# Kernel tuning notes

Measured on AMD Instinct MI355X. Metric: run time of the kernel, lower is better.

## Reference

```python
"""Hybrid chunk-causal streaming-encoder trunk (4 layers).

Even layers: differential attention (A) and an RG-LRU recurrence (B) run as
parallel head groups. They share one combined input projection and one output
projection, and their outputs are concatenated. Odd layers: chunked gMLP
spatial gating (C). Every layer is followed by a squared-ReLU MLP. All
sub-layers are RMSNorm pre-norm with plain residual adds, and there is one
final RMSNorm. No positional encoding is added anywhere.

Input  x: (BATCH, SEQ, D_MODEL) float32
Output  : (BATCH, SEQ, D_MODEL)
"""
import math
import jax, jax.numpy as jnp
from jax import lax

D_MODEL = 1024
BATCH = 8
SEQ = 4096
DEPTH = 4

CHUNK = 64
Q_BLOCK = 128
N_EVEN = (DEPTH + 1) // 2
N_ODD = DEPTH // 2
DIFF_HEADS = 4
DIFF_HEAD_DIM = 64
DIFF_V_DIM = 2 * DIFF_HEAD_DIM
DIFF_WIDTH = DIFF_HEADS * DIFF_V_DIM
LRU_WIDTH = 512
LRU_BLOCKS = 8
LRU_BLOCK_DIM = LRU_WIDTH // LRU_BLOCKS
LRU_C = 8.0
CONV_WIDTH = 4
AB_IN = 3 * DIFF_WIDTH + 2 * LRU_WIDTH
AB_OUT = DIFF_WIDTH + LRU_WIDTH
SGU_WIDTH = D_MODEL
SGU_GROUPS = 8
SGU_GROUP_DIM = SGU_WIDTH // SGU_GROUPS
SGU_BLOCK = 128
D_FF = 4 * D_MODEL
EPS = 1e-6


def rms_norm(x, g):
    xf = x.astype(jnp.float32)
    y = xf * lax.rsqrt(jnp.mean(xf * xf, axis=-1, keepdims=True) + EPS)
    return (y * g.astype(jnp.float32)).astype(x.dtype)


def layer_norm(x, g, b):
    xf = x.astype(jnp.float32)
    mu = jnp.mean(xf, axis=-1, keepdims=True)
    var = jnp.mean(jnp.square(xf - mu), axis=-1, keepdims=True)
    y = (xf - mu) * lax.rsqrt(var + EPS)
    return (y * g.astype(jnp.float32) + b.astype(jnp.float32)).astype(x.dtype)


def diff_attention(q, k, v, lam, lam_init, subln_g):
    b, s, _ = q.shape
    nb = s // Q_BLOCK
    qb = q.reshape(b, nb, Q_BLOCK, DIFF_HEADS, 2, DIFF_HEAD_DIM).swapaxes(0, 1)
    k = k.reshape(b, s, DIFF_HEADS, 2, DIFF_HEAD_DIM)
    v = v.reshape(b, s, DIFF_HEADS, DIFF_V_DIM)
    scale = DIFF_HEAD_DIM ** -0.5
    k_chunk = jnp.arange(s) // CHUNK

    def block(args):
        q_blk, i = args
        scores = jnp.einsum('bqhmd,bkhmd->bhmqk', q_blk, k).astype(jnp.float32) * scale
        q_chunk = (i * Q_BLOCK + jnp.arange(Q_BLOCK)) // CHUNK
        mask = k_chunk[None, :] <= q_chunk[:, None]
        probs = jax.nn.softmax(jnp.where(mask, scores, -jnp.inf), axis=-1)
        w = probs[:, :, 0] - lam * probs[:, :, 1]
        return jnp.einsum('bhqk,bkhv->bqhv', w.astype(v.dtype), v)

    out = lax.map(block, (qb, jnp.arange(nb)))
    out = out.swapaxes(0, 1).reshape(b, s, DIFF_HEADS, DIFF_V_DIM)
    out = rms_norm(out, subln_g) * (1.0 - lam_init)
    return out.reshape(b, s, DIFF_WIDTH)


def rg_lru_branch(xb, gate, conv_w, conv_b, wa, ba, wx, bx, lam):
    c = xb.shape[-1]
    xc = lax.conv_general_dilated(
        xb, conv_w[:, None, :].astype(xb.dtype), window_strides=(1,),
        padding=[(CONV_WIDTH - 1, 0)], dimension_numbers=('NWC', 'WIO', 'NWC'),
        feature_group_count=c) + conv_b
    b, s, _ = xc.shape
    xh = xc.reshape(b, s, LRU_BLOCKS, LRU_BLOCK_DIM)
    r = jax.nn.sigmoid(jnp.einsum('bshi,hij->bshj', xh, wa).reshape(b, s, c) + ba)
    i = jax.nn.sigmoid(jnp.einsum('bshi,hij->bshj', xh, wx).reshape(b, s, c) + bx)
    log_a = -LRU_C * r.astype(jnp.float32) * jax.nn.softplus(-lam.astype(jnp.float32))
    a = jnp.exp(log_a)
    bt = jnp.sqrt(-jnp.expm1(2.0 * log_a)) * (i * xc).astype(jnp.float32)

    def combine(left, right):
        a1, b1 = left
        a2, b2 = right
        return a1 * a2, a2 * b1 + b2

    _, h = lax.associative_scan(combine, (a, bt), axis=1)
    return jax.nn.gelu(gate) * h.astype(xb.dtype)


def spatial_gating(z, ln_g, ln_b, w_s, b_s):
    u, v = jnp.split(z, 2, axis=-1)
    v = layer_norm(v, ln_g, ln_b)
    b, s, _ = v.shape
    vb = v.reshape(b, s // SGU_BLOCK, SGU_BLOCK, SGU_GROUPS, SGU_GROUP_DIM)
    pos_chunk = jnp.arange(SGU_BLOCK) // CHUNK
    mask = pos_chunk[None, :] <= pos_chunk[:, None]
    w = jnp.where(mask[None], w_s, 0)
    mixed = jnp.einsum('gpq,bnqgc->bnpgc', w, vb) + b_s.T[None, None, :, :, None]
    return u * mixed.reshape(b, s, SGU_WIDTH)


def setup_inputs(seed: int = 0) -> dict:
    key = jax.random.key(seed)
    ks = iter(jax.random.split(key, 40))

    def nrm(shape, scale):
        return jax.random.normal(next(ks), shape, jnp.float32) * scale

    x = nrm((BATCH, SEQ, D_MODEL), 1.0)
    norm_mix = 1.0 + nrm((DEPTH, D_MODEL), 0.02)
    norm_ffn = 1.0 + nrm((DEPTH, D_MODEL), 0.02)
    norm_final = 1.0 + nrm((D_MODEL,), 0.02)
    ab_w_in = nrm((N_EVEN, D_MODEL, AB_IN), D_MODEL ** -0.5)
    diff_lq1 = nrm((N_EVEN, DIFF_HEAD_DIM), 0.1)
    diff_lk1 = nrm((N_EVEN, DIFF_HEAD_DIM), 0.1)
    diff_lq2 = nrm((N_EVEN, DIFF_HEAD_DIM), 0.1)
    diff_lk2 = nrm((N_EVEN, DIFF_HEAD_DIM), 0.1)
    diff_subln = 1.0 + nrm((N_EVEN, DIFF_V_DIM), 0.02)
    lru_conv_w = nrm((N_EVEN, CONV_WIDTH, LRU_WIDTH), CONV_WIDTH ** -0.5)
    lru_conv_b = nrm((N_EVEN, LRU_WIDTH), 0.01)
    lru_wa = nrm((N_EVEN, LRU_BLOCKS, LRU_BLOCK_DIM, LRU_BLOCK_DIM), LRU_BLOCK_DIM ** -0.5)
    lru_ba = nrm((N_EVEN, LRU_WIDTH), 0.01)
    lru_wx = nrm((N_EVEN, LRU_BLOCKS, LRU_BLOCK_DIM, LRU_BLOCK_DIM), LRU_BLOCK_DIM ** -0.5)
    lru_bx = nrm((N_EVEN, LRU_WIDTH), 0.01)
    a0 = jax.random.uniform(next(ks), (N_EVEN, LRU_WIDTH), jnp.float32, 0.9, 0.999)
    s0 = a0 ** (1.0 / LRU_C)
    lru_lambda = jnp.log(s0) - jnp.log1p(-s0)
    ab_w_out = nrm((N_EVEN, AB_OUT, D_MODEL), AB_OUT ** -0.5)
    c_w_in = nrm((N_ODD, D_MODEL, 2 * SGU_WIDTH), D_MODEL ** -0.5)
    c_ln_g = 1.0 + nrm((N_ODD, SGU_WIDTH), 0.02)
    c_ln_b = nrm((N_ODD, SGU_WIDTH), 0.01)
    c_w_s = nrm((N_ODD, SGU_GROUPS, SGU_BLOCK, SGU_BLOCK), SGU_BLOCK ** -0.5)
    c_b_s = 1.0 + nrm((N_ODD, SGU_GROUPS, SGU_BLOCK), 0.01)
    c_w_out = nrm((N_ODD, SGU_WIDTH, D_MODEL), SGU_WIDTH ** -0.5)
    ffn_w1 = nrm((DEPTH, D_MODEL, D_FF), D_MODEL ** -0.5)
    ffn_w2 = nrm((DEPTH, D_FF, D_MODEL), D_FF ** -0.5)
    return {'x': x, 'norm_mix': norm_mix, 'norm_ffn': norm_ffn, 'norm_final': norm_final,
            'ab_w_in': ab_w_in, 'diff_lq1': diff_lq1, 'diff_lk1': diff_lk1,
            'diff_lq2': diff_lq2, 'diff_lk2': diff_lk2, 'diff_subln': diff_subln,
            'lru_conv_w': lru_conv_w, 'lru_conv_b': lru_conv_b, 'lru_wa': lru_wa,
            'lru_ba': lru_ba, 'lru_wx': lru_wx, 'lru_bx': lru_bx, 'lru_lambda': lru_lambda,
            'ab_w_out': ab_w_out, 'c_w_in': c_w_in, 'c_ln_g': c_ln_g, 'c_ln_b': c_ln_b,
            'c_w_s': c_w_s, 'c_b_s': c_b_s, 'c_w_out': c_w_out,
            'ffn_w1': ffn_w1, 'ffn_w2': ffn_w2}


def reference(x, norm_mix, norm_ffn, norm_final, ab_w_in, diff_lq1, diff_lk1,
              diff_lq2, diff_lk2, diff_subln, lru_conv_w, lru_conv_b, lru_wa,
              lru_ba, lru_wx, lru_bx, lru_lambda, ab_w_out, c_w_in, c_ln_g, c_ln_b,
              c_w_s, c_b_s, c_w_out, ffn_w1, ffn_w2):
    splits = [DIFF_WIDTH, 2 * DIFF_WIDTH, 3 * DIFF_WIDTH, 3 * DIFF_WIDTH + LRU_WIDTH]
    for layer in range(DEPTH):
        h = rms_norm(x, norm_mix[layer])
        if layer % 2 == 0:
            e = layer // 2
            proj = h @ ab_w_in[e]
            q, k, v, xb, gate = jnp.split(proj, splits, axis=-1)
            lam_init = 0.8 - 0.6 * math.exp(-0.3 * layer)
            lam = (jnp.exp(jnp.sum(diff_lq1[e].astype(jnp.float32) * diff_lk1[e].astype(jnp.float32)))
                   - jnp.exp(jnp.sum(diff_lq2[e].astype(jnp.float32) * diff_lk2[e].astype(jnp.float32)))
                   + lam_init)
            ya = diff_attention(q, k, v, lam, lam_init, diff_subln[e])
            yb = rg_lru_branch(xb, gate, lru_conv_w[e], lru_conv_b[e], lru_wa[e], lru_ba[e],
                               lru_wx[e], lru_bx[e], lru_lambda[e])
            mix = jnp.concatenate([ya, yb], axis=-1) @ ab_w_out[e]
        else:
            o = layer // 2
            z = jax.nn.gelu(h @ c_w_in[o])
            mix = spatial_gating(z, c_ln_g[o], c_ln_b[o], c_w_s[o], c_b_s[o]) @ c_w_out[o]
        x = x + mix
        h = rms_norm(x, norm_ffn[layer])
        x = x + jnp.square(jax.nn.relu(h @ ffn_w1[layer])) @ ffn_w2[layer]
    return rms_norm(x, norm_final)
```

## Files before the change

kernel.hip:

```cpp
#include <hip/hip_runtime.h>
#include <hip/hip_cooperative_groups.h>
#include <cstdio>
#include <cstdint>
namespace cg = cooperative_groups;
namespace pg8 {
#define PG8_LAS __attribute__((address_space(3)))
typedef unsigned short bf16_t;
typedef short bf16x8 __attribute__((ext_vector_type(8)));
typedef float f32x4 __attribute__((ext_vector_type(4)));
typedef unsigned u32x4 __attribute__((ext_vector_type(4)));
constexpr int BM = 256, BK = 64, HALF = 128, HTB = HALF * BK * 2  , STAGE_BYTES = 8 * HTB, NXCD = 8, WGM = 8;

__host__ __device__ __forceinline__ int lds_byte(int r, int c) { const int st = (r >> 4) * 2 + (c >> 5), rr = r & 15, cc = c & 31, ob = rr * 64 + cc * 2; return st * 1024 + (ob ^ (((ob >> 9) & 1) << 5)); }
__host__ __device__ __forceinline__ void stage_rc(int b, int& R, int& C) { const int st = b / 1024, sb = b % 1024, swz = sb ^ (((sb >> 9) & 1) << 5); R = (st >> 1) * 16 + swz / 64; C = (st & 1) * 32 + (swz % 64) / 2; }
__host__ __device__ __forceinline__ int perm32(int rho) { const int n = rho >> 4, i = rho & 15; return 8 * (i >> 2) + 4 * n + (i & 3); }

struct Unit { int pm, pn, ui; };
struct Gemm { const bf16_t* A; const bf16_t* Bt; int M, N, K; };

struct StaticOrder {
    int nM, nN, nwg, G, c;
    __host__ __device__ void init(int M, int N, int G_, int c_) { nM = M / BM; nN = N / BM; nwg = nM * nN; G = G_; c = c_; }
    __host__ __device__ bool next(int i, Unit& u) const {
        const long L = (long)i * G + c; if (L >= nwg) return false;
// ... 224 lines not shown
#pragma unroll
        for (int a = 0; a < 2; ++a)
#pragma unroll
            for (int b = 0; b < 2; ++b)
#pragma unroll
                for (int m = 0; m < 4; ++m)
#pragma unroll
                    for (int n = 0; n < 2; ++n) acc[a][b][m][n] = (f32x4){0.f, 0.f, 0.f, 0.f};
        cur = nxt; cA = nA; cB = nB; ++ui;
        if constexpr (ALIGN_EPI) { if (wr == 1) PG8_BAR; }
    }
    PG8_WAIT_V(0);
    if constexpr (!ALIGN_EPI) { if (wr == 0) PG8_BAR; }
    PG8_BAR;
    if constexpr (Epi::AFTER_DRAIN) { E.fused(acc, cur, wr, wc, fr, fq, lds, wid, lane); S.done(cur); }
#undef PG8_SA
#undef PG8_SB
#undef PG8_STAGE
#undef PG8_LDA
#undef PG8_LDB
#undef PG8_MMA
#undef PG8_WAIT_V
#undef PG8_WAIT_L
#undef PG8_BAR
#undef PG8_SCHED
}
}
#define LAS __attribute__((address_space(3)))
typedef unsigned short bf16_t;
typedef short bf16x8 __attribute__((ext_vector_type(8)));
typedef float f32x4 __attribute__((ext_vector_type(4)));
typedef float f32x16 __attribute__((ext_vector_type(16)));
typedef unsigned u32x4 __attribute__((ext_vector_type(4)));
typedef unsigned u32x2 __attribute__((ext_vector_type(2)));
typedef float f32x2 __attribute__((ext_vector_type(2)));
using pg8::cvtpk; using pg8::gelu_tanh; using pg8::RMS_EPS;
constexpr int NB = 8, SEQ = 4096, DM = 1024, MTOK = NB * SEQ, DFF = 4096;
constexpr int PROJ_LD = 2048;
constexpr float QK_C2 = 0.125f * 1.4426950408889634f;
constexpr size_t MiB = 1u << 20;
constexpr size_t WS_CTL = 0;
constexpr size_t WS_PART = 1 * MiB;
constexpr size_t WS_LNS = 3 * MiB;
constexpr size_t WS_SMALL = 7 * MiB;
constexpr size_t SM_LRUW = 0;
constexpr size_t SM_WS = 256 * 1024;
constexpr size_t SM_LAM = 768 * 1024;
constexpr size_t WS_WIN = 8 * MiB;
constexpr size_t WS_WOUT = 18 * MiB;
constexpr size_t WS_CIN = 22 * MiB;
constexpr size_t WS_COUT = 30 * MiB;
constexpr size_t WS_W1 = 34 * MiB;
constexpr size_t WS_W2 = 66 * MiB;
constexpr size_t WS_XB = 98 * MiB;
constexpr size_t WS_Y = 162 * MiB;
constexpr size_t WS_H = 226 * MiB;
constexpr size_t WS_VT = WS_H + 128 * MiB;
constexpr size_t WS_END = 482 * MiB;
constexpr int LDS_BYTES = 147456;
constexpr int LDS_CTL = 146432;
constexpr int N_LRU_UNITS = 64, N_ATT_UNITS = NB * 4 * 32;

struct Params { const float* in[26]; float* out; unsigned char* ws; };

__device__ __forceinline__ float bf2f(unsigned short b) { return __uint_as_float((unsigned)b << 16); }
__device__ __forceinline__ float wave_sum(float v) {
#pragma unroll
    for (int o = 1; o < 64; o <<= 1) v += __shfl_xor(v, o);
    return v;
}
__device__ __forceinline__ float xhalf_max(float v) { auto rr = __builtin_amdgcn_permlane32_swap(__float_as_uint(v), __float_as_uint(v), false, false); return fmaxf(__uint_as_float(rr[0]), __uint_as_float(rr[1])); }
__device__ __forceinline__ float xhalf_sum(float v) { auto rr = __builtin_amdgcn_permlane32_swap(__float_as_uint(v), __float_as_uint(v), false, false); return __uint_as_float(rr[0]) + __uint_as_float(rr[1]); }
__device__ __forceinline__ float max3f(float a, float b, float c) { float r; asm("v_max3_f32 %0, %1, %2, %3" : "=v"(r) : "v"(a), "v"(b), "v"(c)); return r; }
__device__ __forceinline__ int crow(int i, int h) { return (i & 3) + 8 * (i >> 2) + 4 * h; }
#define MFMA32(a, b, c) __builtin_amdgcn_mfma_f32_32x32x16_bf16((a), (b), (c), 0, 0, 0)
#define WG_BAR() __syncthreads()

#define XB_TMO      128
#define XB_XCNT(j)  (256  + 64 * (j))
#define XB_XSUB(j)  (1280 + 64 * (j))
#define XB_XGEN(j)  (2304 + 64 * (j))
#define XB_TOP      3328
#define XB_TOPGEN   3392
#define XCD_BAR_WORDS 3456
#define XB_SPIN_CAP (1u << 23)

__device__ __forceinline__ unsigned xb_ld(unsigned* p)              { return __hip_atomic_load(p, __ATOMIC_RELAXED, __HIP_MEMORY_SCOPE_AGENT); }
__device__ __forceinline__ unsigned xb_add(unsigned* p, unsigned v) { return __hip_atomic_fetch_add(p, v, __ATOMIC_RELAXED, __HIP_MEMORY_SCOPE_AGENT); }
__device__ __forceinline__ unsigned xb_xcc_id() { return (unsigned)__builtin_amdgcn_s_getreg((3 << 11) | 20) & 0xFu; }
#define XB_SPIN(cond, bar) do { unsigned _sp = 0; while (cond) { __builtin_amdgcn_s_sleep(1); \
    if ((++_sp & 255u) == 0u) { if (xb_ld(&(bar)[XB_TMO])) break; if (_sp > XB_SPIN_CAP) { atomicAdd(&(bar)[XB_TMO], 1u); break; } } } } while (0)

struct XcdBarrier {
    unsigned* bar; unsigned x;
    volatile LAS unsigned* st;
};

__device__ __forceinline__ XcdBarrier xcd_barrier_post(unsigned* bar, volatile LAS unsigned* st) {
    XcdBarrier b; b.bar = bar; b.x = xb_xcc_id(); b.st = st;
    if (threadIdx.x == 0) (void)xb_add(&bar[XB_XCNT(b.x)], 1u);
    return b;
}
__device__ __forceinline__ void xcd_barrier_complete(unsigned* bar, unsigned x, unsigned& nloc, unsigned& nx) {
    const unsigned G = gridDim.x * gridDim.y * gridDim.z;
    unsigned sum, cnt, mine, sp = 0u;
    for (;;) {
        sum = 0u; cnt = 0u; mine = 0u;
#pragma unroll
        for (unsigned j = 0; j < 16; ++j) { const unsigned c = xb_ld(&bar[XB_XCNT(j)]); sum += c; cnt += (c > 0u) ? 1u : 0u; mine = (j == x) ? c : mine; }
        if (sum == G) break;
        __builtin_amdgcn_s_sleep(1);
        if ((++sp & 255u) == 0u) { if (xb_ld(&bar[XB_TMO])) break; if (sp > XB_SPIN_CAP) { atomicAdd(&bar[XB_TMO], 1u); break; } }
    }
    nloc = mine > 0u ? mine : 1u; nx = cnt > 0u ? cnt : 1u;
}

__device__ __forceinline__ void xcd_barrier(const XcdBarrier& b) {
    asm volatile("s_waitcnt vmcnt(0)" ::: "memory");
    __syncthreads();
    if (threadIdx.x == 0) {
        unsigned* bar = b.bar;
        __builtin_amdgcn_s_waitcnt(0);
        unsigned nloc = b.st[0], nx = b.st[1];
        if (nloc == 0u) { xcd_barrier_complete(bar, b.x, nloc, nx); b.st[0] = nloc; b.st[1] = nx; }
        const unsigned old = xb_add(&bar[XB_XSUB(b.x)], 1u);
        const unsigned gen = old / nloc;
        if (old + 1u == (gen + 1u) * nloc) {
            __builtin_amdgcn_fence(__ATOMIC_RELEASE, "agent");
            asm volatile("s_waitcnt vmcnt(0)" ::: "memory");
            const unsigned og = xb_add(&bar[XB_TOP], 1u);
            const unsigned tg = og / nx;
            if (og + 1u == (tg + 1u) * nx) xb_add(&bar[XB_TOPGEN], 1u);
            else XB_SPIN(xb_ld(&bar[XB_TOPGEN]) == tg, bar);
            __builtin_amdgcn_fence(__ATOMIC_ACQUIRE, "agent");
            xb_add(&bar[XB_XGEN(b.x)], 1u);
            asm volatile("s_waitcnt vmcnt(0)" ::: "memory");
        } else {
            XB_SPIN(xb_ld(&bar[XB_XGEN(b.x)]) == gen, bar);
            __builtin_amdgcn_fence(__ATOMIC_ACQUIRE, "agent");
            asm volatile("s_waitcnt vmcnt(0)" ::: "memory");
        }
    }
    __syncthreads();
}

constexpr int CW_BAR = 16384;

struct P0Item { const float* W; bf16_t* WT; const float* gain; int K, N, k0, n0, r0; float cs; };
__device__ __forceinline__ P0Item p0_decode(const Params& P, unsigned char* ws, int it) {
    constexpr int I_WIN = 16 * 80, I_WOUT = 16 * 32, I_CIN = 16 * 64, I_COUT = 16 * 32, I_W1 = 16 * 128, I_W2 = 64 * 32;
    constexpr int T0 = 2 * I_WIN, T1 = T0 + 2 * I_WOUT, T2 = T1 + 2 * I_CIN, T3 = T2 + 2 * I_COUT, T4 = T3 + 4 * I_W1;
    P0Item d; int mode = 0, item;
    if (it < T0) { const int e = it / I_WIN; item = it % I_WIN; d.W = P.in[4] + (size_t)e * 1024 * 2560; d.K = 1024; d.N = 2560; d.WT = (bf16_t*)(ws + WS_WIN) + (size_t)e * 2560 * 1024; d.gain = P.in[1] + (2 * e) * 1024; mode = 1; }
    else if (it < T1) { const int e = (it - T0) / I_WOUT; item = (it - T0) % I_WOUT; d.W = P.in[17] + (size_t)e * 1024 * 1024; d.K = 1024; d.N = 1024; d.WT = (bf16_t*)(ws + WS_WOUT) + (size_t)e * 1024 * 1024; d.gain = nullptr; }
    else if (it < T2) { const int o = (it - T1) / I_CIN; item = (it - T1) % I_CIN; d.W = P.in[18] + (size_t)o * 1024 * 2048; d.K = 1024; d.N = 2048; d.WT = (bf16_t*)(ws + WS_CIN) + (size_t)o * 2048 * 1024; d.gain = P.in[1] + (2 * o + 1) * 1024; }
    else if (it < T3) { const int o = (it - T2) / I_COUT; item = (it - T2) % I_COUT; d.W = P.in[23] + (size_t)o * 1024 * 1024; d.K = 1024; d.N = 1024; d.WT = (bf16_t*)(ws + WS_COUT) + (size_t)o * 1024 * 1024; d.gain = nullptr; }
    else if (it < T4) { const int l = (it - T3) / I_W1; item = (it - T3) % I_W1; d.W = P.in[24] + (size_t)l * 1024 * 4096; d.K = 1024; d.N = 4096; d.WT = (bf16_t*)(ws + WS_W1) + (size_t)l * 4096 * 1024; d.gain = P.in[2] + l * 1024; }
    else { const int l = (it - T4) / I_W2; item = (it - T4) % I_W2; d.W = P.in[25] + (size_t)l * 4096 * 1024; d.K = 4096; d.N = 1024; d.WT = (bf16_t*)(ws + WS_W2) + (size_t)l * 1024 * 4096; d.gain = nullptr; }
    const int nblk = d.N / 32, kb = item / nblk, nb = item % nblk; d.k0 = 64 * kb; d.n0 = 32 * nb; d.cs = 1.0f; d.r0 = d.n0;
    if (mode == 1) { if (d.n0 < 512) d.cs = QK_C2; d.r0 = (d.n0 < 1024) ? d.n0 : ((d.n0 < 1536) ? d.n0 + 1024 : d.n0 - 512); }
    return d;
}
__device__ __forceinline__ void p0_load(const P0Item& d, int lane, f32x4 (&v)[8], float (&g)[8]) {
#pragma unroll
    for (int i = 0; i < 8; ++i) { const int kk = 8 * i + (lane >> 3), c4 = lane & 7;
        v[i] = __builtin_nontemporal_load((const f32x4*)(d.W + (size_t)(d.k0 + kk) * d.N + d.n0 + 4 * c4));
        g[i] = d.gain ? d.gain[d.k0 + kk] * d.cs : d.cs; }
}
__device__ __forceinline__ void p0_store(const P0Item& d, int lane, const f32x4 (&v)[8], const float (&g)[8], LAS float* scr) {
#pragma unroll
    for (int i = 0; i < 8; ++i) { const int kk = 8 * i + (lane >> 3), c4 = lane & 7;
        scr[kk * 33 + 4 * c4 + 0] = v[i][0] * g[i]; scr[kk * 33 + 4 * c4 + 1] = v[i][1] * g[i]; scr[kk * 33 + 4 * c4 + 2] = v[i][2] * g[i]; scr[kk * 33 + 4 * c4 + 3] = v[i][3] * g[i]; }
    asm volatile("s_waitcnt lgkmcnt(0)" ::: "memory");
    const int c = lane & 7;
#pragma unroll
    for (int j = 0; j < 4; ++j) { const int n = (lane >> 3) + 8 * j; const LAS float* s = scr + (8 * c) * 33 + n;
        u32x4 o; o.x = cvtpk(s[0 * 33], s[1 * 33]); o.y = cvtpk(s[2 * 33], s[3 * 33]); o.z = cvtpk(s[4 * 33], s[5 * 33]); o.w = cvtpk(s[6 * 33], s[7 * 33]);
        __builtin_nontemporal_store(o, (u32x4*)(d.WT + (size_t)(d.r0 + n) * d.K + d.k0 + 8 * c)); }
    asm volatile("s_waitcnt lgkmcnt(0)" ::: "memory");
}
__device__ __forceinline__ void prologue_phase(const Params& P, LAS unsigned char* lds) {
    int tid_ = threadIdx.x; asm volatile("" : "+v"(tid_));
    const int tid = tid_, lane = tid & 63, wave = tid >> 6;
    const int gw = blockIdx.x * 8 + wave, NGW = gridDim.x * 8;
    const int gt = blockIdx.x * 512 + tid, NGT = gridDim.x * 512;
    unsigned char* ws = P.ws;
    if (gt < 64) ((unsigned*)(ws + WS_CTL))[gt] = 0u;
    if (gt < XCD_BAR_WORDS) ((unsigned*)(ws + WS_CTL))[CW_BAR + gt] = 0u;
    if (blockIdx.x == 0 && wave < 2) {
        const int e = wave;
        const float a = wave_sum(P.in[5][e * 64 + lane] * P.in[6][e * 64 + lane]);
        const float b = wave_sum(P.in[7][e * 64 + lane] * P.in[8][e * 64 + lane]);
        const float lam_init = (e == 0) ? 0.2f : (0.8f - 0.6f * 0.54881163609f);
        if (lane == 0) ((float*)(ws + WS_SMALL + SM_LAM))[e] = expf(a) - expf(b) + lam_init;
    }
    {
        bf16_t* dst = (bf16_t*)(ws + WS_SMALL + SM_LRUW);
        for (int t = gt; t < 2 * 2 * 8 * 4096; t += NGT) {
            const int i = t & 63, j = (t >> 6) & 63, h = (t >> 12) & 7, mat = (t >> 15) & 1, e = t >> 16;
            const float v = P.in[mat ? 14 : 12][((size_t)(e * 8 + h) * 64 + i) * 64 + j];
            dst[t] = (bf16_t)(cvtpk(v * -1.4426950408889634f, 0.f) & 0xffffu);
        }
    }
    {
        bf16_t* dst = (bf16_t*)(ws + WS_SMALL + SM_WS);
        for (int t = gt; t < 2 * 8 * 128 * 128; t += NGT) {
            const int q = t & 127, p = (t >> 7) & 127;
            const float v = ((q >> 6) <= (p >> 6)) ? P.in[21][t] : 0.f;
            dst[t] = (bf16_t)(cvtpk(v, 0.f) & 0xffffu);
        }
    }
    {
        LAS float* scr = (LAS float*)(lds + wave * 16384);
        constexpr int NITEMS = 2 * 16 * 80 + 2 * 16 * 32 + 2 * 16 * 64 + 2 * 16 * 32 + 4 * 16 * 128 + 4 * 64 * 32;
        int it = gw; P0Item d; f32x4 v[8]; float g[8];
        if (it < NITEMS) { d = p0_decode(P, ws, it); p0_load(d, lane, v, g); }
        while (it < NITEMS) {
            const int itn = it + NGW; P0Item dn = d; f32x4 vn[8]; float gn[8];
#pragma unroll
            for (int i = 0; i < 8; ++i) { vn[i] = v[i]; gn[i] = g[i]; }
            if (itn < NITEMS) { dn = p0_decode(P, ws, itn); p0_load(dn, lane, vn, gn); }
// ... 123 lines not shown
            AT_PVQ(0); AT_EXPQ(s0, 8, 1); AT_MIX();
            AT_PVQ(1); AT_EXPQ(s1, 0, 2); AT_MIX();
            AT_PVQ(2); AT_EXPQ(s1, 8, 3); AT_MIX();
            AT_PVQ(3);
#undef AT_EXPQ
#undef AT_PVQ
#undef AT_MIX
            l_run += ps;
        }
        if (more) {
#pragma unroll
            for (int i = 0; i < 2; ++i) { *(LAS u32x4*)(lds + noff + kl[i]) = kreg[i]; *(LAS u32x4*)(lds + noff + vl[i]) = vreg[i]; }
        }
        WG_BAR();
    }
    if (tid == 0) pre = atomicAdd(qnext, 1u);
    const float l_tot = xhalf_sum(l_run);
    const float inv = 1.0f / l_tot;
    LAS float* ex = (LAS float*)lds + jg * 4096;
    if (mp == 1) {
        const float sc = lam * inv;
#pragma unroll
        for (int nb = 0; nb < 4; ++nb)
#pragma unroll
            for (int i = 0; i < 16; ++i) ex[(nb * 16 + i) * 64 + lane] = o[nb][i] * sc;
    }
    WG_BAR();
    if (mp == 0) {
        float ss = 0.f;
#pragma unroll
        for (int nb = 0; nb < 4; ++nb)
#pragma unroll
            for (int i = 0; i < 16; ++i) { const float d = o[nb][i] * inv - ex[(nb * 16 + i) * 64 + lane]; o[nb][i] = d; ss += d * d; }
        ss = xhalf_sum(ss);
        const float rstd = rsqrtf(ss * (1.0f / 128.0f) + RMS_EPS) * out_scale;
        bf16_t* yp = Y + (rowbase + qb * 128 + jg * 32 + r) * DM + h * 128 + 4 * hh;
#pragma unroll
        for (int nb = 0; nb < 4; ++nb)
#pragma unroll
            for (int g4 = 0; g4 < 4; ++g4) {
                const int n0 = 32 * nb + 8 * g4;
                const f32x4 gg = *(const f32x4*)(subln + n0 + 4 * hh);
                u32x2 wv; wv.x = cvtpk(o[nb][4 * g4 + 0] * rstd * gg[0], o[nb][4 * g4 + 1] * rstd * gg[1]); wv.y = cvtpk(o[nb][4 * g4 + 2] * rstd * gg[2], o[nb][4 * g4 + 3] * rstd * gg[3]);
                *(u32x2*)(yp + n0) = wv;
            }
    }
    WG_BAR();
}

constexpr int LR_XS = 68;
constexpr int LR_WAVE_BYTES = 32 * LR_XS * 4 + 32 * 64 * 4;
constexpr int LR_CW_OFF = 8 * LR_WAVE_BYTES;
typedef short s16x2_t __attribute__((ext_vector_type(2)));
__device__ __forceinline__ float ldbf(const char* p) { s16x2_t t = {0, *(const short*)p}; return __builtin_bit_cast(float, t); }
__device__ __forceinline__ float sigmoidf_(float x) { return __builtin_amdgcn_rcpf(1.0f + __builtin_amdgcn_exp2f(-1.4426950408889634f * x)); }
__device__ __forceinline__ void lru_unit(const Params& P, int e, int b, int hd, LAS unsigned char* lds) {
    int tid_ = threadIdx.x; asm volatile("" : "+v"(tid_));
    const int tid = tid_, lane = tid & 63, w = __builtin_amdgcn_readfirstlane(tid >> 6), r = lane & 31, hh = lane >> 5;
    const bf16_t* proj = (const bf16_t*)(P.ws + WS_H); bf16_t* Y = (bf16_t*)(P.ws + WS_Y);
    const size_t rowbase = (size_t)b * SEQ;
    const int chg = hd * 64 + lane;
    bf16x8 waf[2][4], wxf[2][4];
    { const bf16_t* wt = (const bf16_t*)(P.ws + WS_SMALL + SM_LRUW) + (size_t)e * 2 * 8 * 4096;
#pragma unroll
      for (int nt = 0; nt < 2; ++nt)
#pragma unroll
          for (int ks = 0; ks < 4; ++ks) {
              waf[nt][ks] = *(const bf16x8*)(wt + (size_t)(0 * 8 + hd) * 4096 + (32 * nt + r) * 64 + 16 * ks + 8 * hh);
              wxf[nt][ks] = *(const bf16x8*)(wt + (size_t)(1 * 8 + hd) * 4096 + (32 * nt + r) * 64 + 16 * ks + 8 * hh);
          } }
    float ba_[2], bx_[2], c8_[2];
#pragma unroll
    for (int nt = 0; nt < 2; ++nt) { const int c = e * 512 + hd * 64 + 32 * nt + r; ba_[nt] = -1.4426950408889634f * P.in[13][c]; bx_[nt] = -1.4426950408889634f * P.in[15][c];
        c8_[nt] = -8.0f * 1.4426950408889634f * log1pf(expf(-P.in[16][c])); }
    const float cw0 = P.in[10][(e * 4 + 0) * 512 + chg], cw1 = P.in[10][(e * 4 + 1) * 512 + chg], cw2 = P.in[10][(e * 4 + 2) * 512 + chg], cw3 = P.in[10][(e * 4 + 3) * 512 + chg];
    const float cb = P.in[11][e * 512 + chg];
    LAS float* xs = (LAS float*)(lds + w * LR_WAVE_BYTES);
    LAS float* bs = (LAS float*)(lds + w * LR_WAVE_BYTES + 32 * LR_XS * 4);
    LAS f32x2* cwl = (LAS f32x2*)(lds + LR_CW_OFF);
    float carry = 0.f;
    const bf16_t* xblk = proj + rowbase * PROJ_LD + 1024 + hd * 64;
    const bf16_t* gblk = proj + rowbase * PROJ_LD + 1536 + hd * 64;
    bf16_t* yblk = Y + rowbase * DM + 512 + hd * 64;
    const char* xbase = (const char*)xblk; const char* gbase = (const char*)gblk; char* ybase = (char*)yblk;
    LAS unsigned char* ximg = (LAS unsigned char*)bs;
    u32x4 xq[5];
    {
#pragma unroll
        for (int i = 0; i < 5; ++i) {
            const int c = lane + 64 * i, row = c >> 3;
            const int grow = w * 32 - 3 + row;
            xq[i] = (u32x4){0u, 0u, 0u, 0u};
            if (c < 280 && grow >= 0) xq[i] = *(const u32x4*)(xbase + ((unsigned)grow * (PROJ_LD * 2) + (unsigned)(c & 7) * 16));
        }
#pragma unroll
        for (int i = 0; i < 5; ++i) { const int c = lane + 64 * i; if (c < 280) *(LAS u32x4*)(ximg + (c >> 3) * 128 + (c & 7) * 16) = xq[i]; }
    }
    for (int tile = 0; tile < SEQ / 256; ++tile) {
        const int p0 = tile * 256 + w * 32;
        {
            float xm3 = bf2f(*(const LAS bf16_t*)(ximg + 0 * 128 + lane * 2)), xm2 = bf2f(*(const LAS bf16_t*)(ximg + 1 * 128 + lane * 2)), xm1 = bf2f(*(const LAS bf16_t*)(ximg + 2 * 128 + lane * 2));
#pragma unroll
            for (int pp = 0; pp < 32; ++pp) {
                const float x0 = bf2f(*(const LAS bf16_t*)(ximg + (3 + pp) * 128 + lane * 2));
                xs[pp * LR_XS + lane] = cb + cw0 * xm3 + cw1 * xm2 + cw2 * xm1 + cw3 * x0;
                xm3 = xm2; xm2 = xm1; xm1 = x0;
            }
        }
        f32x16 ga[2], gx[2];
#pragma unroll
        for (int nt = 0; nt < 2; ++nt)
#pragma unroll
            for (int i = 0; i < 16; ++i) { ga[nt][i] = 0.f; gx[nt][i] = 0.f; }
#pragma unroll
        for (int ks = 0; ks < 4; ++ks) {
            const f32x4 a0 = *(const LAS f32x4*)(xs + r * LR_XS + 16 * ks + 8 * hh), a1 = *(const LAS f32x4*)(xs + r * LR_XS + 16 * ks + 8 * hh + 4);
            u32x4 pk; pk.x = cvtpk(a0[0], a0[1]); pk.y = cvtpk(a0[2], a0[3]); pk.z = cvtpk(a1[0], a1[1]); pk.w = cvtpk(a1[2], a1[3]);
            const bf16x8 af = __builtin_bit_cast(bf16x8, pk);
#pragma unroll
            for (int nt = 0; nt < 2; ++nt) { ga[nt] = MFMA32(af, waf[nt][ks], ga[nt]); gx[nt] = MFMA32(af, wxf[nt][ks], gx[nt]); }
        }
#pragma unroll
        for (int nt = 0; nt < 2; ++nt)
#pragma unroll
            for (int i = 0; i < 16; ++i) {
                const int pos = crow(i, hh), ch = 32 * nt + r;
                const float rg = __builtin_amdgcn_rcpf(1.0f + __builtin_amdgcn_exp2f(ga[nt][i] + ba_[nt])), ig = __builtin_amdgcn_rcpf(1.0f + __builtin_amdgcn_exp2f(gx[nt][i] + bx_[nt]));
                const float a = __builtin_amdgcn_exp2f(c8_[nt] * rg);
                const float mult = __builtin_amdgcn_sqrtf(fmaxf(1.0f - a * a, 0.f));
                const float xc = xs[pos * LR_XS + ch];
                xs[pos * LR_XS + ch] = a;
                bs[pos * 64 + ch] = mult * ig * xc;
            }
        float gr[32];
        { const unsigned go = (unsigned)p0 * (PROJ_LD * 2) + lane * 2;
#pragma unroll
          for (int pp = 0; pp < 32; ++pp) gr[pp] = ldbf(gbase + (go + (unsigned)pp * (PROJ_LD * 2))); }
        if (tile + 1 < SEQ / 256) {
#pragma unroll
            for (int i = 0; i < 5; ++i) { const int c = lane + 64 * i;
                if (c < 280) xq[i] = *(const u32x4*)(xbase + ((unsigned)(p0 + 256 - 3 + (c >> 3)) * (PROJ_LD * 2) + (unsigned)(c & 7) * 16)); }
        }
        {
            float hl = 0.f, cp = 1.f;
#pragma unroll 8
            for (int pp = 0; pp < 32; ++pp) {
                const float a = xs[pp * LR_XS + lane], bt = bs[pp * 64 + lane];
                hl = a * hl + bt; cp *= a;
                bs[pp * 64 + lane] = hl; xs[pp * LR_XS + lane] = cp;
            }
            cwl[((tile & 1) * 8 + w) * 64 + lane] = (f32x2){cp, hl};
        }
        WG_BAR();
        {
            float cin = carry, call = carry;
#pragma unroll
            for (int ww = 0; ww < 8; ++ww) { const f32x2 ab = cwl[((tile & 1) * 8 + ww) * 64 + lane]; call = ab[0] * call + ab[1]; if (ww + 1 == w) cin = call; }
            carry = call;
            const unsigned yo = (unsigned)p0 * (DM * 2) + lane * 2;
#pragma unroll
            for (int pp = 0; pp < 32; ++pp) {
                const float hv = bs[pp * 64 + lane] + xs[pp * LR_XS + lane] * cin;
                *(bf16_t*)(ybase + (yo + (unsigned)pp * (DM * 2))) = (bf16_t)(cvtpk(gr[pp] * hv, 0.f) & 0xffffu);
            }
        }
        if (tile + 1 < SEQ / 256) {
#pragma unroll
            for (int i = 0; i < 5; ++i) { const int c = lane + 64 * i; if (c < 280) *(LAS u32x4*)(ximg + (c >> 3) * 128 + (c & 7) * 16) = xq[i]; }
        }
    }
    WG_BAR();
}

constexpr int SG_RS = 288, SG_IMG = 128 * SG_RS, SG_STAT = SG_IMG, SG_OUT = SG_IMG + 1024, SG_OS = 132;
typedef short v4i16_t __attribute__((ext_vector_type(4)));
__device__ __forceinline__ v4i16_t lds_tr16(const LAS unsigned char* p) { return __builtin_amdgcn_ds_read_tr16_b64_v4i16((LAS v4i16_t*)p); }
__device__ __forceinline__ void sgu_unit(const Params& P, int o, int unit, LAS unsigned char* lds) {
    int tid_ = threadIdx.x; asm volatile("" : "+v"(tid_));
    const int tid = tid_, lane = tid & 63, w = __builtin_amdgcn_readfirstlane(tid >> 6), r = lane & 31, hh = lane >> 5;
    const bf16_t* Z = (const bf16_t*)(P.ws + WS_H); bf16_t* Y = (bf16_t*)(P.ws + WS_Y);
    const int g = unit & 7; const size_t row0 = (size_t)(unit >> 3) * 128;
    const int c16 = tid & 15, qt = tid >> 4;
    LAS f32x2* stat = (LAS f32x2*)(lds + SG_STAT);
    if (tid < 128) {
        const f32x4* lp = (const f32x4*)((const float*)(P.ws + WS_LNS) + (row0 + tid) * 32);
        float sum = 0.f, sq = 0.f;
#pragma unroll
        for (int i = 0; i < 8; ++i) { const f32x4 t = lp[i]; sum += t[0] + t[2]; sq += t[1] + t[3]; }
        const float mean = sum * (1.0f / 1024.0f), var = sq * (1.0f / 1024.0f) - mean * mean;
        stat[tid] = (f32x2){mean, rsqrtf(var + RMS_EPS)};
    }
    u32x4 zraw[4], uraw[4];
#pragma unroll
    for (int i = 0; i < 4; ++i) { const bf16_t* zp = Z + (row0 + qt + 32 * i) * PROJ_LD + g * 128 + c16 * 8; zraw[i] = *(const u32x4*)(zp + 1024); uraw[i] = *(const u32x4*)zp; }
    float lg[8], lb[8];
    { const float* gp = P.in[19] + o * 1024 + g * 128 + c16 * 8; const float* bp = P.in[20] + o * 1024 + g * 128 + c16 * 8;
      const f32x4 g0 = *(const f32x4*)gp, g1 = *(const f32x4*)(gp + 4), b0 = *(const f32x4*)bp, b1 = *(const f32x4*)(bp + 4);
#pragma unroll
      for (int e2 = 0; e2 < 4; ++e2) { lg[e2] = g0[e2]; lg[4 + e2] = g1[e2]; lb[e2] = b0[e2]; lb[4 + e2] = b1[e2]; } }
    WG_BAR();
#pragma unroll
    for (int i = 0; i < 4; ++i) {
        const int q = qt + 32 * i; const f32x2 st = stat[q]; const u32x4 raw = zraw[i];
        float v[8];
        v[0] = __uint_as_float(raw.x << 16); v[1] = __uint_as_float(raw.x & 0xffff0000u); v[2] = __uint_as_float(raw.y << 16); v[3] = __uint_as_float(raw.y & 0xffff0000u);
        v[4] = __uint_as_float(raw.z << 16); v[5] = __uint_as_float(raw.z & 0xffff0000u); v[6] = __uint_as_float(raw.w << 16); v[7] = __uint_as_float(raw.w & 0xffff0000u);
#pragma unroll
        for (int e2 = 0; e2 < 8; ++e2) v[e2] = (v[e2] - st[0]) * st[1] * lg[e2] + lb[e2];
        u32x4 pk; pk.x = cvtpk(v[0], v[1]); pk.y = cvtpk(v[2], v[3]); pk.z = cvtpk(v[4], v[5]); pk.w = cvtpk(v[6], v[7]);
        *(LAS u32x4*)(lds + q * SG_RS + c16 * 16) = pk;
    }
    WG_BAR();
    const int pb = w >> 1, cb0 = (w & 1) * 2;
    f32x16 acc[2];
#pragma unroll
    for (int cc = 0; cc < 2; ++cc)
#pragma unroll
        for (int i = 0; i < 16; ++i) acc[cc][i] = 0.f;
    const bf16_t* wsm = (const bf16_t*)(P.ws + WS_SMALL + SM_WS) + ((size_t)(o * 8 + g) * 128 + 32 * pb + r) * 128 + 8 * hh;
    const int trb = (8 * hh + ((lane & 15) >> 2)) * SG_RS + (16 * ((lane >> 4) & 1) + 4 * (lane & 3)) * 2;
#pragma unroll
    for (int ks = 0; ks < 8; ++ks) {
        if (pb >= 2 || ks < 4) {
            const bf16x8 af = *(const bf16x8*)(wsm + 16 * ks);
#pragma unroll
            for (int cc = 0; cc < 2; ++cc) {
                const LAS unsigned char* tp = lds + trb + 16 * ks * SG_RS + 32 * (cb0 + cc) * 2;
                const v4i16_t lo = lds_tr16(tp), hi = lds_tr16(tp + 4 * SG_RS);
                const bf16x8 bfr = (bf16x8){lo[0], lo[1], lo[2], lo[3], hi[0], hi[1], hi[2], hi[3]};
                acc[cc] = MFMA32(af, bfr, acc[cc]);
            }
        }
    }
    const float* bsp = P.in[22] + (o * 8 + g) * 128 + 32 * pb;
    LAS float* oimg = (LAS float*)(lds + SG_OUT);
#pragma unroll
    for (int cc = 0; cc < 2; ++cc)
#pragma unroll
        for (int i = 0; i < 16; ++i) { const int pl = crow(i, hh); oimg[(32 * pb + pl) * SG_OS + 32 * (cb0 + cc) + r] = acc[cc][i] + bsp[pl]; }
    WG_BAR();
#pragma unroll
    for (int i = 0; i < 4; ++i) {
        const int p = qt + 32 * i; const u32x4 raw = uraw[i];
        const f32x4 m0 = *(const LAS f32x4*)(oimg + p * SG_OS + c16 * 8), m1 = *(const LAS f32x4*)(oimg + p * SG_OS + c16 * 8 + 4);
        u32x4 pk;
        pk.x = cvtpk(__uint_as_float(raw.x << 16) * m0[0], __uint_as_float(raw.x & 0xffff0000u) * m0[1]); pk.y = cvtpk(__uint_as_float(raw.y << 16) * m0[2], __uint_as_float(raw.y & 0xffff0000u) * m0[3]);
        pk.z = cvtpk(__uint_as_float(raw.z << 16) * m1[0], __uint_as_float(raw.z & 0xffff0000u) * m1[1]); pk.w = cvtpk(__uint_as_float(raw.w << 16) * m1[2], __uint_as_float(raw.w & 0xffff0000u) * m1[3]);
        *(u32x4*)(Y + (row0 + p) * DM + g * 128 + c16 * 8) = pk;
    }
}

__device__ __forceinline__ void final_norm_phase(const Params& P) {
    int tid_ = threadIdx.x; asm volatile("" : "+v"(tid_));
    const int tid = tid_, lane = tid & 63, wave = tid >> 6;
    const int gw = blockIdx.x * 8 + wave, NGW = gridDim.x * 8;
    const bf16_t* xb = (const bf16_t*)(P.ws + WS_XB);
    const f32x4* gp = (const f32x4*)P.in[3] + lane;
    f32x4 gv[4];
#pragma unroll
    for (int j = 0; j < 4; ++j) gv[j] = gp[64 * j];
    for (int m = gw; m < MTOK; m += 2 * NGW) {
        const int m1 = (m + NGW < MTOK) ? m + NGW : m;
        const u32x2* xr0 = (const u32x2*)(xb + (size_t)m * DM) + lane;
        const u32x2* xr1 = (const u32x2*)(xb + (size_t)m1 * DM) + lane;
        u32x2 t0[4], t1[4];
#pragma unroll
        for (int j = 0; j < 4; ++j) { t0[j] = xr0[64 * j]; t1[j] = xr1[64 * j]; }
        f32x4 v0[4], v1[4]; float s0 = 0.f, s1 = 0.f;
#pragma unroll
        for (int j = 0; j < 4; ++j) {
            v0[j][0] = __uint_as_float(t0[j].x << 16); v0[j][1] = __uint_as_float(t0[j].x & 0xffff0000u); v0[j][2] = __uint_as_float(t0[j].y << 16); v0[j][3] = __uint_as_float(t0[j].y & 0xffff0000u);
            v1[j][0] = __uint_as_float(t1[j].x << 16); v1[j][1] = __uint_as_float(t1[j].x & 0xffff0000u); v1[j][2] = __uint_as_float(t1[j].y << 16); v1[j][3] = __uint_as_float(t1[j].y & 0xffff0000u);
            s0 += (v0[j][0] * v0[j][0] + v0[j][1] * v0[j][1]) + (v0[j][2] * v0[j][2] + v0[j][3] * v0[j][3]);
            s1 += (v1[j][0] * v1[j][0] + v1[j][1] * v1[j][1]) + (v1[j][2] * v1[j][2] + v1[j][3] * v1[j][3]); }
        const float rs0 = rsqrtf(wave_sum(s0) * (1.0f / 1024.0f) + RMS_EPS), rs1 = rsqrtf(wave_sum(s1) * (1.0f / 1024.0f) + RMS_EPS);
        f32x4* o0 = (f32x4*)(P.out + (size_t)m * DM) + lane;
#pragma unroll
        for (int j = 0; j < 4; ++j) o0[64 * j] = v0[j] * rs0 * gv[j];
        if (m1 != m) {
            f32x4* o1 = (f32x4*)(P.out + (size_t)m1 * DM) + lane;
#pragma unroll
            for (int j = 0; j < 4; ++j) o1[64 * j] = v1[j] * rs1 * gv[j];
        }
    }
}

constexpr int LDS_RSL = 131072;
template <bool COLS> __device__ __forceinline__ void fill_rs(LAS float* rsl, const pg8::StaticOrder& S, const float* part) {
    int tid_ = threadIdx.x; asm volatile("" : "+v"(tid_));
    LAS int* ul = (LAS int*)(rsl + 14 * 256);
    if (tid_ < 16) { pg8::Unit u; int v = -1; if (tid_ < 14 && S.next(tid_, u)) v = COLS ? u.pn : u.pm; ul[tid_] = v; }
    __syncthreads();
    for (int idx = tid_; idx < 14 * 256; idx += 512) {
        const int p = ul[idx >> 8]; if (p < 0) break;
        rsl[idx] = pg8::rs_from_part(part, p * 256 + (idx & 255));
    }
    __syncthreads();
}

__global__ void __launch_bounds__(512, 2) fwd_kernel(Params P) {
    extern __shared__ __attribute__((aligned(16))) unsigned char lds_raw[];
    LAS unsigned char* lds = (LAS unsigned char*)lds_raw;
    cg::grid_group grid = cg::this_grid();
    unsigned char* ws = P.ws;
    const int G = gridDim.x, bx = blockIdx.x;
    bf16_t* XB = (bf16_t*)(ws + WS_XB); bf16_t* YB = (bf16_t*)(ws + WS_Y); bf16_t* HB = (bf16_t*)(ws + WS_H); bf16_t* VT = (bf16_t*)(ws + WS_VT);
    float* part = (float*)(ws + WS_PART); pg8::f32x2v* lns = (pg8::f32x2v*)(ws + WS_LNS);

    LAS unsigned* misc = (LAS unsigned*)(lds + LDS_CTL);
    if (threadIdx.x < 16) misc[threadIdx.x] = 0u;
    __syncthreads();
    prologue_phase(P, lds);
    grid.sync();
    const XcdBarrier xbar = xcd_barrier_post((unsigned*)(ws + WS_CTL) + CW_BAR, (volatile LAS unsigned*)(misc + 8));
#define GSYNC() xcd_barrier(xbar)

    for (int l = 0; l < 4; ++l) {
        const int e = l >> 1;
        if ((l & 1) == 0) {
            { const bf16_t* Wt = (const bf16_t*)(ws + WS_WIN) + (size_t)e * 2560 * 1024;
              { pg8::Gemm g{XB, Wt, MTOK, 2048, 1024}; pg8::StaticOrder S; S.init(MTOK, 2048, G, bx);
                fill_rs<false>((LAS float*)(lds + LDS_RSL), S, part);
                pg8::EpiScaleAct<0, false, 6> E{HB, PROJ_LD, (const LAS float*)(lds + LDS_RSL), lns};
                pg8::gemm_phase<pg8::EpiScaleAct<0, false, 6>, pg8::StaticOrder, true, true>(lds, g, S, E); }
              { pg8::Gemm g{Wt + (size_t)2048 * 1024, XB, 512, MTOK, 1024}; pg8::StaticOrder S; S.init(512, MTOK, G, bx);
                fill_rs<true>((LAS float*)(lds + LDS_RSL), S, part);
                pg8::EpiVT E{VT, MTOK, (const LAS float*)(lds + LDS_RSL)};
                pg8::gemm_phase<pg8::EpiVT, pg8::StaticOrder, true, true>(lds, g, S, E); } }
            GSYNC();
            { const float lam = ((const float*)(ws + WS_SMALL + SM_LAM))[e];
              const float lam_init = (e == 0) ? 0.2f : (0.8f - 0.6f * 0.54881163609f);
              LAS unsigned* bc = (LAS unsigned*)(lds + LDS_CTL);
              unsigned* qbase = (unsigned*)(ws + WS_CTL) + e * 8;
              for (int kq = 0; kq < 8; ++kq) {
                  const int xq = (bx + kq) & 7;
                  if (kq == 1) {
                      int t_ = threadIdx.x; asm volatile("" : "+v"(t_));
                      if (t_ >= 1 && t_ < 8) bc[t_] = __hip_atomic_load(qbase + ((bx + t_) & 7), __ATOMIC_RELAXED, __HIP_MEMORY_SCOPE_AGENT);
                      WG_BAR();
                  }
                  if (kq >= 1 && bc[kq] >= (unsigned)(8 + 128)) continue;
                  if (threadIdx.x == 0) bc[0] = atomicAdd(qbase + xq, 1u);
                  for (;;) {
                      WG_BAR();
                      const unsigned idx = bc[0];
                      WG_BAR();
                      if (idx >= (unsigned)(8 + 128)) break;
                      unsigned pre = 0u;
                      if (idx < 8u) { lru_unit(P, e, xq, (int)idx, lds); if (threadIdx.x == 0) pre = atomicAdd(qbase + xq, 1u); }
                      else { const int a = (int)idx - 8; const int qb = 31 - (a >> 2), h = a & 3;
                             attn_unit(HB, VT, YB, P.in[9] + e * 128, lam, 1.0f - lam_init, xq, h, qb, qbase + xq, pre, lds); }
                      if (threadIdx.x == 0) bc[0] = pre;
                  }
              } }
            GSYNC();
        } else {
            { const bf16_t* Wt = (const bf16_t*)(ws + WS_CIN) + (size_t)e * 2048 * 1024;
              pg8::Gemm g{XB, Wt, MTOK, 2048, 1024}; pg8::StaticOrder S; S.init(MTOK, 2048, G, bx);
              fill_rs<false>((LAS float*)(lds + LDS_RSL), S, part);
              pg8::EpiScaleAct<1, true> E{HB, PROJ_LD, (const LAS float*)(lds + LDS_RSL), lns};
              pg8::gemm_phase<pg8::EpiScaleAct<1, true>, pg8::StaticOrder, true, true>(lds, g, S, E); }
            GSYNC();
            for (int u = bx; u < 2048; u += G) sgu_unit(P, e, u, lds);
            GSYNC();
        }
        { const bf16_t* Wt = (l & 1) ? (const bf16_t*)(ws + WS_COUT) + (size_t)e * 1024 * 1024 : (const bf16_t*)(ws + WS_WOUT) + (size_t)e * 1024 * 1024;
          pg8::Gemm g{YB, Wt, MTOK, 1024, 1024}; pg8::StaticOrder S; S.init(MTOK, 1024, G, bx);
          pg8::EpiResid E{XB, part};
          pg8::gemm_phase<pg8::EpiResid, pg8::StaticOrder, true, true>(lds, g, S, E); }
        GSYNC();
        { const bf16_t* Wt = (const bf16_t*)(ws + WS_W1) + (size_t)l * 4096 * 1024;
          pg8::Gemm g{XB, Wt, MTOK, 4096, 1024}; pg8::StaticOrder S; S.init(MTOK, 4096, G, bx);
          fill_rs<false>((LAS float*)(lds + LDS_RSL), S, part);
          pg8::EpiScaleAct<2, false> E{HB, DFF, (const LAS float*)(lds + LDS_RSL), lns};
          pg8::gemm_phase<pg8::EpiScaleAct<2, false>, pg8::StaticOrder, true, true>(lds, g, S, E); }
        GSYNC();
        { const bf16_t* Wt = (const bf16_t*)(ws + WS_W2) + (size_t)l * 1024 * 4096;
          pg8::Gemm g{HB, Wt, MTOK, 1024, 4096}; pg8::StaticOrder S; S.init(MTOK, 1024, G, bx);
          pg8::EpiResid E{XB, part};
          pg8::gemm_phase<pg8::EpiResid, pg8::StaticOrder, true, true>(lds, g, S, E); }
        GSYNC();
    }
    final_norm_phase(P);
}

extern "C" void kernel_launch(void* const* d_in, const int* in_sizes, int n_in, void* d_out, int out_size, void* d_ws, size_t ws_size, hipStream_t stream) {
    static int grid = 0;
    if (grid == 0) {
        if (n_in != 26 || in_sizes[0] != MTOK * DM || out_size != MTOK * DM || ws_size < WS_END) {
            fprintf(stderr, "kernel_launch: unexpected shapes (n_in %d, in0 %d, out %d, ws %zu; need ws >= %zu); nothing launched\n", n_in, n_in > 0 ? in_sizes[0] : -1, out_size, ws_size, (size_t)WS_END);
            grid = -1; return; }
        int dev = 0, cus = 0, per_cu = 0;
        if (hipGetDevice(&dev) != hipSuccess || hipDeviceGetAttribute(&cus, hipDeviceAttributeMultiprocessorCount, dev) != hipSuccess) { fprintf(stderr, "kernel_launch: device query failed\n"); grid = -1; return; }
        if (hipFuncSetAttribute((const void*)fwd_kernel, hipFuncAttributeMaxDynamicSharedMemorySize, LDS_BYTES) != hipSuccess) { fprintf(stderr, "kernel_launch: hipFuncSetAttribute failed\n"); grid = -1; return; }
        if (hipOccupancyMaxActiveBlocksPerMultiprocessor(&per_cu, (const void*)fwd_kernel, 512, LDS_BYTES) != hipSuccess || per_cu < 1) { fprintf(stderr, "kernel_launch: occupancy query gave %d\n", per_cu); per_cu = 1; }
        (void)hipGetLastError();
        grid = cus * per_cu;
    }
    if (grid < 0) return;
    Params p{};
    for (int i = 0; i < 26; ++i) p.in[i] = (const float*)d_in[i];
    p.out = (float*)d_out; p.ws = (unsigned char*)d_ws;
    void* args[] = {&p};
    hipError_t err = hipLaunchCooperativeKernel((const void*)fwd_kernel, dim3(grid), dim3(512), args, LDS_BYTES, stream);
    if (err != hipSuccess) fprintf(stderr, "kernel_launch: cooperative launch failed: %s (grid %d)\n", hipGetErrorString(err), grid);
}
```

Baseline: 3.805 ms.

## Use XCD-local barriers between FFN GEMM phases and register-cache LRU conv inputs

Adds a local mode to the hierarchical XCD barrier. When every block's index maps to its own XCD and the grid is a multiple of 8, the barriers after the output-projection and FFN-W1 GEMMs only synchronise blocks within one XCD, which relies on the static work order keeping the data dependencies XCD-local. A mismatch counter checks the block-to-XCD mapping at runtime before the local mode is enabled. It also replaces the LDS staging of the RG-LRU conv input window with per-lane register loads, dropping LDS writes and reads at the cost of more registers and scalar loads. The correctness of the local barrier depends on row-tile ownership matching across consecutive GEMMs.

```diff
diff --git a/kernel.hip b/kernel.hip
--- a/kernel.hip
+++ b/kernel.hip
@@ -330,7 +330,10 @@
 #define XB_XGEN(j)  (2304 + 64 * (j))
 #define XB_TOP      3328
 #define XB_TOPGEN   3392
-#define XCD_BAR_WORDS 3456
+#define XB_MISM     192
+#define XB_LSUB(j)  (3456 + 64 * (j))
+#define XB_LGEN(j)  (4480 + 64 * (j))
+#define XCD_BAR_WORDS 5504
 #define XB_SPIN_CAP (1u << 23)
 
 __device__ __forceinline__ unsigned xb_ld(unsigned* p)              { return __hip_atomic_load(p, __ATOMIC_RELAXED, __HIP_MEMORY_SCOPE_AGENT); }
@@ -346,7 +349,10 @@
 
 __device__ __forceinline__ XcdBarrier xcd_barrier_post(unsigned* bar, volatile LAS unsigned* st) {
     XcdBarrier b; b.bar = bar; b.x = xb_xcc_id(); b.st = st;
-    if (threadIdx.x == 0) (void)xb_add(&bar[XB_XCNT(b.x)], 1u);
+    if (threadIdx.x == 0) {
+        if ((blockIdx.x & 7u) != b.x) { (void)xb_add(&bar[XB_MISM], 1u); asm volatile("s_waitcnt vmcnt(0)" ::: "memory"); }
+        (void)xb_add(&bar[XB_XCNT(b.x)], 1u);
+    }
     return b;
 }
 __device__ __forceinline__ void xcd_barrier_complete(unsigned* bar, unsigned x, unsigned& nloc, unsigned& nx) {
@@ -363,7 +369,7 @@
     nloc = mine > 0u ? mine : 1u; nx = cnt > 0u ? cnt : 1u;
 }
 
-__device__ __forceinline__ void xcd_barrier(const XcdBarrier& b) {
+__device__ __forceinline__ void xcd_barrier(const XcdBarrier& b, bool local = false) {
     asm volatile("s_waitcnt vmcnt(0)" ::: "memory");
     __syncthreads();
     if (threadIdx.x == 0) {
@@ -371,20 +377,23 @@
         __builtin_amdgcn_s_waitcnt(0);
         unsigned nloc = b.st[0], nx = b.st[1];
         if (nloc == 0u) { xcd_barrier_complete(bar, b.x, nloc, nx); b.st[0] = nloc; b.st[1] = nx; }
-        const unsigned old = xb_add(&bar[XB_XSUB(b.x)], 1u);
+        unsigned xx = b.x; asm volatile("" : "+s"(xx));
+        const unsigned old = xb_add(&bar[XB_XSUB(xx)], 1u);
         const unsigned gen = old / nloc;
         if (old + 1u == (gen + 1u) * nloc) {
+          if (!local) {
             __builtin_amdgcn_fence(__ATOMIC_RELEASE, "agent");
             asm volatile("s_waitcnt vmcnt(0)" ::: "memory");
             const unsigned og = xb_add(&bar[XB_TOP], 1u);
             const unsigned tg = og / nx;
             if (og + 1u == (tg + 1u) * nx) xb_add(&bar[XB_TOPGEN], 1u);
             else XB_SPIN(xb_ld(&bar[XB_TOPGEN]) == tg, bar);
+          }
             __builtin_amdgcn_fence(__ATOMIC_ACQUIRE, "agent");
-            xb_add(&bar[XB_XGEN(b.x)], 1u);
+            xb_add(&bar[XB_XGEN(xx)], 1u);
             asm volatile("s_waitcnt vmcnt(0)" ::: "memory");
         } else {
-            XB_SPIN(xb_ld(&bar[XB_XGEN(b.x)]) == gen, bar);
+            XB_SPIN(xb_ld(&bar[XB_XGEN(xx)]) == gen, bar);
             __builtin_amdgcn_fence(__ATOMIC_ACQUIRE, "agent");
             asm volatile("s_waitcnt vmcnt(0)" ::: "memory");
         }
@@ -674,27 +683,24 @@
     const bf16_t* xblk = proj + rowbase * PROJ_LD + 1024 + hd * 64;
     const bf16_t* gblk = proj + rowbase * PROJ_LD + 1536 + hd * 64;
     bf16_t* yblk = Y + rowbase * DM + 512 + hd * 64;
+    float xr[35];
     const char* xbase = (const char*)xblk; const char* gbase = (const char*)gblk; char* ybase = (char*)yblk;
-    LAS unsigned char* ximg = (LAS unsigned char*)bs;
-    u32x4 xq[5];
-    {
-#pragma unroll
-        for (int i = 0; i < 5; ++i) {
-            const int c = lane + 64 * i, row = c >> 3;
-            const int grow = w * 32 - 3 + row;
-            xq[i] = (u32x4){0u, 0u, 0u, 0u};
-            if (c < 280 && grow >= 0) xq[i] = *(const u32x4*)(xbase + ((unsigned)grow * (PROJ_LD * 2) + (unsigned)(c & 7) * 16));
-        }
-#pragma unroll
-        for (int i = 0; i < 5; ++i) { const int c = lane + 64 * i; if (c < 280) *(LAS u32x4*)(ximg + (c >> 3) * 128 + (c & 7) * 16) = xq[i]; }
-    }
+    { const unsigned xo = (unsigned)(w * 32) * (PROJ_LD * 2) + lane * 2;
+#pragma unroll
+      for (int j = 0; j < 3; ++j) xr[j] = 0.f;
+      if (w > 0) {
+#pragma unroll
+          for (int j = 0; j < 3; ++j) xr[j] = ldbf(xbase + (xo - (unsigned)(3 - j) * (PROJ_LD * 2)));
+      }
+#pragma unroll
+      for (int pp = 0; pp < 32; ++pp) xr[3 + pp] = ldbf(xbase + (xo + (unsigned)pp * (PROJ_LD * 2))); }
     for (int tile = 0; tile < SEQ / 256; ++tile) {
         const int p0 = tile * 256 + w * 32;
         {
-            float xm3 = bf2f(*(const LAS bf16_t*)(ximg + 0 * 128 + lane * 2)), xm2 = bf2f(*(const LAS bf16_t*)(ximg + 1 * 128 + lane * 2)), xm1 = bf2f(*(const LAS bf16_t*)(ximg + 2 * 128 + lane * 2));
+            float xm3 = xr[0], xm2 = xr[1], xm1 = xr[2];
 #pragma unroll
             for (int pp = 0; pp < 32; ++pp) {
-                const float x0 = bf2f(*(const LAS bf16_t*)(ximg + (3 + pp) * 128 + lane * 2));
+                const float x0 = xr[3 + pp];
                 xs[pp * LR_XS + lane] = cb + cw0 * xm3 + cw1 * xm2 + cw2 * xm1 + cw3 * x0;
                 xm3 = xm2; xm2 = xm1; xm1 = x0;
             }
@@ -729,9 +735,9 @@
 #pragma unroll
           for (int pp = 0; pp < 32; ++pp) gr[pp] = ldbf(gbase + (go + (unsigned)pp * (PROJ_LD * 2))); }
         if (tile + 1 < SEQ / 256) {
-#pragma unroll
-            for (int i = 0; i < 5; ++i) { const int c = lane + 64 * i;
-                if (c < 280) xq[i] = *(const u32x4*)(xbase + ((unsigned)(p0 + 256 - 3 + (c >> 3)) * (PROJ_LD * 2) + (unsigned)(c & 7) * 16)); }
+            const unsigned xo = (unsigned)(p0 + 256 - 3) * (PROJ_LD * 2) + lane * 2;
+#pragma unroll
+            for (int j = 0; j < 35; ++j) xr[j] = ldbf(xbase + (xo + (unsigned)j * (PROJ_LD * 2)));
         }
         {
             float hl = 0.f, cp = 1.f;
@@ -755,10 +761,6 @@
                 const float hv = bs[pp * 64 + lane] + xs[pp * LR_XS + lane] * cin;
                 *(bf16_t*)(ybase + (yo + (unsigned)pp * (DM * 2))) = (bf16_t)(cvtpk(gr[pp] * hv, 0.f) & 0xffffu);
             }
-        }
-        if (tile + 1 < SEQ / 256) {
-#pragma unroll
-            for (int i = 0; i < 5; ++i) { const int c = lane + 64 * i; if (c < 280) *(LAS u32x4*)(ximg + (c >> 3) * 128 + (c & 7) * 16) = xq[i]; }
         }
     }
     WG_BAR();
@@ -920,6 +922,7 @@
                 pg8::EpiVT E{VT, MTOK, (const LAS float*)(lds + LDS_RSL)};
                 pg8::gemm_phase<pg8::EpiVT, pg8::StaticOrder, true, true>(lds, g, S, E); } }
             GSYNC();
+            if (l == 0 && threadIdx.x == 0) misc[12] = (((unsigned)G & 7u) == 0u && xb_ld(xbar.bar + XB_MISM) == 0u) ? 1u : 0u;
             { const float lam = ((const float*)(ws + WS_SMALL + SM_LAM))[e];
               const float lam_init = (e == 0) ? 0.2f : (0.8f - 0.6f * 0.54881163609f);
               LAS unsigned* bc = (LAS unsigned*)(lds + LDS_CTL);
@@ -960,13 +963,13 @@
           pg8::Gemm g{YB, Wt, MTOK, 1024, 1024}; pg8::StaticOrder S; S.init(MTOK, 1024, G, bx);
           pg8::EpiResid E{XB, part};
           pg8::gemm_phase<pg8::EpiResid, pg8::StaticOrder, true, true>(lds, g, S, E); }
-        GSYNC();
+        xcd_barrier(xbar, *(volatile LAS unsigned*)(misc + 12) != 0u);
         { const bf16_t* Wt = (const bf16_t*)(ws + WS_W1) + (size_t)l * 4096 * 1024;
           pg8::Gemm g{XB, Wt, MTOK, 4096, 1024}; pg8::StaticOrder S; S.init(MTOK, 4096, G, bx);
           fill_rs<false>((LAS float*)(lds + LDS_RSL), S, part);
           pg8::EpiScaleAct<2, false> E{HB, DFF, (const LAS float*)(lds + LDS_RSL), lns};
           pg8::gemm_phase<pg8::EpiScaleAct<2, false>, pg8::StaticOrder, true, true>(lds, g, S, E); }
-        GSYNC();
+        xcd_barrier(xbar, *(volatile LAS unsigned*)(misc + 12) != 0u);
         { const bf16_t* Wt = (const bf16_t*)(ws + WS_W2) + (size_t)l * 1024 * 4096;
           pg8::Gemm g{HB, Wt, MTOK, 1024, 4096}; pg8::StaticOrder S; S.init(MTOK, 1024, G, bx);
           pg8::EpiResid E{XB, part};
```

Measured after the change: 3.768 ms. No clear change (-1.0%).
